# Kernel optimization log

Hardware: AMD Instinct MI355X
Metric: run time of the kernel (lower is better)

Reference implementation:

```python
import jax, jax.numpy as jnp
from jax import lax
import numpy as np

D_MODEL = 1024
BATCH = 2
SEQ = 16384
DEPTH = 2
DEC_BATCH = 4
DEC_SEQ = 4096

GRID_W = 64
N_MEM = 256
EPS = 1e-6
CONV_W = 1024
CONV_K = 3
NA_HEADS = 16
NA_HEAD_DIM = 64
NA_W = NA_HEADS * NA_HEAD_DIM
NA_WIN_ROWS = 8
NA_WIN_COLS = 16
LRU_W = 1024
LRU_BLOCKS = 8
LRU_BW = LRU_W // LRU_BLOCKS
LRU_CONV_K = 4
LRU_C = 8.0
SGU_W = 1024
SGU_GROUPS = 8
SGU_GD = SGU_W // SGU_GROUPS
SGU_CHUNK = 128
MEM_HEADS = 4
MEM_HEAD_DIM = 128
MEM_W = MEM_HEADS * MEM_HEAD_DIM
N_EVEN = (DEPTH + 1) // 2
N_ODD = DEPTH // 2
EVEN_SIZES = (CONV_W, CONV_W, CONV_W, CONV_W, NA_W, NA_W, NA_W, NA_W, MEM_W, MEM_W)
ODD_SIZES = (LRU_W, LRU_W, SGU_W, SGU_W, SGU_W, MEM_W, MEM_W)
EVEN_IN = sum(EVEN_SIZES)
ODD_IN = sum(ODD_SIZES)
EVEN_OUT = CONV_W + NA_W + MEM_W
ODD_OUT = LRU_W + SGU_W + MEM_W


def rmsnorm(x, g):
    xf = x.astype(jnp.float32)
    y = xf * lax.rsqrt(jnp.mean(xf * xf, axis=-1, keepdims=True) + EPS)
    return (y * g.astype(jnp.float32)).astype(x.dtype)


def split_cols(z, sizes):
    idx = [int(s) for s in np.cumsum(sizes)[:-1]]
    return jnp.split(z, idx, axis=-1)


def depthwise_conv(x, w, b, pad_left):
    K = w.shape[0]
    T = x.shape[1]
    xp = jnp.pad(x, ((0, 0), (pad_left, K - 1 - pad_left), (0, 0)))
    y = b
    for j in range(K):
        y = y + w[j] * xp[:, j:j + T]
    return y


def neighbourhood_attention(q, k, v, rpb):
    Bsz, T, H, Dh = q.shape
    rows = T // GRID_W
    wr = min(NA_WIN_ROWS, rows)
    qg = q.reshape(Bsz, rows, GRID_W, H, Dh) * (Dh ** -0.5)
    kg = k.reshape(Bsz, rows, GRID_W, H, Dh)
    vg = v.reshape(Bsz, rows, GRID_W, H, Dh)
    col = jnp.arange(GRID_W)
    cstart = jnp.clip(col - NA_WIN_COLS // 2, 0, GRID_W - NA_WIN_COLS)
    col_ok = (col[None, :] >= cstart[:, None]) & (col[None, :] < cstart[:, None] + NA_WIN_COLS)
    dc_idx = jnp.clip(col[None, :] - col[:, None], -(NA_WIN_COLS - 1), NA_WIN_COLS - 1) + NA_WIN_COLS - 1
    rpb32 = rpb.astype(jnp.float32)

    def row_block(r):
        rstart = jnp.clip(r - wr // 2, 0, rows - wr)
        k_blk = lax.dynamic_slice_in_dim(kg, rstart, wr, axis=1)
        v_blk = lax.dynamic_slice_in_dim(vg, rstart, wr, axis=1)
        q_r = lax.dynamic_index_in_dim(qg, r, axis=1, keepdims=False)
        s = jnp.einsum('bchd,bwkhd->bhcwk', q_r, k_blk).astype(jnp.float32)
        dr_idx = rstart + jnp.arange(wr) - r + NA_WIN_ROWS - 1
        bias = rpb32[:, dr_idx[None, :, None], dc_idx[:, None, :]]
        s = jnp.where(col_ok[None, None, :, None, :], s + bias[None], -jnp.inf)
        p = jax.nn.softmax(s, axis=(-2, -1)).astype(v.dtype)
        return jnp.einsum('bhcwk,bwkhd->bchd', p, v_blk)

    out = lax.map(row_block, jnp.arange(rows))
    return jnp.moveaxis(out, 0, 1).reshape(Bsz, T, H * Dh)


def memory_attention(q, mem_k, mem_v):
    Bsz, T = q.shape[:2]
    s = jnp.einsum('bthd,bmhd->bhtm', q, mem_k).astype(jnp.float32) * (MEM_HEAD_DIM ** -0.5)
    p = jax.nn.softmax(s, axis=-1).astype(q.dtype)
    return jnp.einsum('bhtm,bmhd->bthd', p, mem_v).reshape(Bsz, T, MEM_W)


def lru_combine(c1, c2):
    a1, b1 = c1
    a2, b2 = c2
    return a1 * a2, a2 * b1 + b2


def rglru_direction(xc, wa, ba, wi, bi, lam, reverse):
    Bsz, T, _ = xc.shape
    xb = xc.reshape(Bsz, T, LRU_BLOCKS, LRU_BW)
    r = jax.nn.sigmoid(jnp.einsum('btni,nij->btnj', xb, wa.astype(jnp.float32)).reshape(Bsz, T, LRU_W) + ba.astype(jnp.float32))
    i = jax.nn.sigmoid(jnp.einsum('btni,nij->btnj', xb, wi.astype(jnp.float32)).reshape(Bsz, T, LRU_W) + bi.astype(jnp.float32))
    log_a = -LRU_C * r * jax.nn.softplus(-lam.astype(jnp.float32))
    a = jnp.exp(log_a)
    b = jnp.sqrt(-jnp.expm1(2.0 * log_a)) * (i * xc)
    _, h = lax.associative_scan(lru_combine, (a, b), axis=1, reverse=reverse)
    return h


def spatial_gating(u, v, g, ws, bs):
    Bsz, T, _ = v.shape
    vn = rmsnorm(v, g).reshape(Bsz, T // SGU_CHUNK, SGU_CHUNK, SGU_GROUPS, SGU_GD)
    mixed = jnp.einsum('gpq,bnqgd->bnpgd', ws, vn) + bs.T[None, None, :, :, None]
    return u * mixed.reshape(Bsz, T, SGU_W)


def even_mixer(h, mem_k, mem_v, w_in, conv_w, conv_b, rpb, w_out):
    Bsz, T, _ = h.shape
    bg, cg, xv, ga, q, k, v, gb, qm, gm = split_cols(h @ w_in, EVEN_SIZES)
    ya = bg * depthwise_conv(cg * xv, conv_w, conv_b, CONV_K // 2) * jax.nn.silu(ga)
    hs = (Bsz, T, NA_HEADS, NA_HEAD_DIM)
    yb = neighbourhood_attention(q.reshape(hs), k.reshape(hs), v.reshape(hs), rpb) * jax.nn.silu(gb)
    ym = memory_attention(qm.reshape(Bsz, T, MEM_HEADS, MEM_HEAD_DIM), mem_k, mem_v) * jax.nn.silu(gm)
    return jnp.concatenate([ya, yb, ym], axis=-1) @ w_out


def odd_mixer(h, mem_k, mem_v, w_in, conv_w, conv_b, lru_wa, lru_ba, lru_wi, lru_bi, lru_lam,
              sgu_g, sgu_w, sgu_b, w_out):
    Bsz, T, _ = h.shape
    xr, gc, u, v, gd, qm, gm = split_cols(h @ w_in, ODD_SIZES)
    xc = depthwise_conv(xr, conv_w, conv_b, LRU_CONV_K // 2).astype(jnp.float32)
    hc = (rglru_direction(xc, lru_wa[0], lru_ba[0], lru_wi[0], lru_bi[0], lru_lam[0], False)
          + rglru_direction(xc, lru_wa[1], lru_ba[1], lru_wi[1], lru_bi[1], lru_lam[1], True))
    yc = hc.astype(h.dtype) * jax.nn.silu(gc)
    yd = spatial_gating(u, v, sgu_g, sgu_w, sgu_b) * jax.nn.silu(gd)
    ym = memory_attention(qm.reshape(Bsz, T, MEM_HEADS, MEM_HEAD_DIM), mem_k, mem_v) * jax.nn.silu(gm)
    return jnp.concatenate([yc, yd, ym], axis=-1) @ w_out


def trunk(x, mem, norm_g, mem_norm_g, w_mem_kv, ev_w_in, ev_conv_w, ev_conv_b, ev_rpb, ev_w_out,
          od_w_in, od_conv_w, od_conv_b, od_lru_wa, od_lru_ba, od_lru_wi, od_lru_bi, od_lru_lam,
          od_sgu_g, od_sgu_w, od_sgu_b, od_w_out, final_g):
    Bsz, n_mem, _ = mem.shape
    for layer in range(DEPTH):
        mk, mv = split_cols(rmsnorm(mem, mem_norm_g[layer]) @ w_mem_kv[layer], (MEM_W, MEM_W))
        mk = mk.reshape(Bsz, n_mem, MEM_HEADS, MEM_HEAD_DIM)
        mv = mv.reshape(Bsz, n_mem, MEM_HEADS, MEM_HEAD_DIM)
        h = rmsnorm(x, norm_g[layer])
        if layer % 2 == 0:
            e = layer // 2
            x = x + even_mixer(h, mk, mv, ev_w_in[e], ev_conv_w[e], ev_conv_b[e], ev_rpb[e], ev_w_out[e])
        else:
            o = layer // 2
            x = x + odd_mixer(h, mk, mv, od_w_in[o], od_conv_w[o], od_conv_b[o], od_lru_wa[o], od_lru_ba[o],
                              od_lru_wi[o], od_lru_bi[o], od_lru_lam[o], od_sgu_g[o], od_sgu_w[o], od_sgu_b[o],
                              od_w_out[o])
    return rmsnorm(x, final_g)


def setup_inputs(seed: int = 0) -> dict:
    key = jax.random.key(seed)
    ks = jax.random.split(key, 32)
    f32 = jnp.float32

    def nrm(k, shape, scale):
        return jax.random.normal(k, shape, f32) * scale

    a0 = jax.random.uniform(ks[20], (N_ODD, 2, LRU_W), f32, minval=0.9, maxval=0.999)
    return {
        "x_prompt": nrm(ks[0], (BATCH, SEQ, D_MODEL), 1.0),
        "x_sample": nrm(ks[1], (DEC_BATCH, DEC_SEQ, D_MODEL), 1.0),
        "mem_prompt": nrm(ks[2], (BATCH, N_MEM, D_MODEL), 1.0),
        "mem_sample": nrm(ks[3], (DEC_BATCH, N_MEM, D_MODEL), 1.0),
        "norm_g": 1.0 + nrm(ks[4], (DEPTH, D_MODEL), 0.01),
        "mem_norm_g": 1.0 + nrm(ks[5], (DEPTH, D_MODEL), 0.01),
        "w_mem_kv": nrm(ks[6], (DEPTH, D_MODEL, 2 * MEM_W), D_MODEL ** -0.5),
        "ev_w_in": nrm(ks[7], (N_EVEN, D_MODEL, EVEN_IN), D_MODEL ** -0.5),
        "ev_conv_w": nrm(ks[8], (N_EVEN, CONV_K, CONV_W), CONV_K ** -0.5),
        "ev_conv_b": nrm(ks[9], (N_EVEN, CONV_W), 0.01),
        "ev_rpb": nrm(ks[10], (N_EVEN, NA_HEADS, 2 * NA_WIN_ROWS - 1, 2 * NA_WIN_COLS - 1), 0.1),
        "ev_w_out": nrm(ks[11], (N_EVEN, EVEN_OUT, D_MODEL), EVEN_OUT ** -0.5),
        "od_w_in": nrm(ks[12], (N_ODD, D_MODEL, ODD_IN), D_MODEL ** -0.5),
        "od_conv_w": nrm(ks[13], (N_ODD, LRU_CONV_K, LRU_W), LRU_CONV_K ** -0.5),
        "od_conv_b": nrm(ks[14], (N_ODD, LRU_W), 0.01),
        "od_lru_wa": nrm(ks[15], (N_ODD, 2, LRU_BLOCKS, LRU_BW, LRU_BW), LRU_BW ** -0.5),
        "od_lru_ba": nrm(ks[16], (N_ODD, 2, LRU_W), 0.1),
        "od_lru_wi": nrm(ks[17], (N_ODD, 2, LRU_BLOCKS, LRU_BW, LRU_BW), LRU_BW ** -0.5),
        "od_lru_bi": nrm(ks[18], (N_ODD, 2, LRU_W), 0.1),
        "od_lru_lam": jnp.log(a0) - jnp.log1p(-a0),
        "od_sgu_g": 1.0 + nrm(ks[21], (N_ODD, SGU_W), 0.01),
        "od_sgu_w": nrm(ks[22], (N_ODD, SGU_GROUPS, SGU_CHUNK, SGU_CHUNK), SGU_CHUNK ** -0.5),
        "od_sgu_b": 1.0 + nrm(ks[23], (N_ODD, SGU_GROUPS, SGU_CHUNK), 0.01),
        "od_w_out": nrm(ks[24], (N_ODD, ODD_OUT, D_MODEL), ODD_OUT ** -0.5),
        "final_g": 1.0 + nrm(ks[25], (D_MODEL,), 0.01),
    }


def reference(x_prompt, x_sample, mem_prompt, mem_sample, norm_g, mem_norm_g, w_mem_kv, ev_w_in, ev_conv_w,
              ev_conv_b, ev_rpb, ev_w_out, od_w_in, od_conv_w, od_conv_b, od_lru_wa, od_lru_ba, od_lru_wi,
              od_lru_bi, od_lru_lam, od_sgu_g, od_sgu_w, od_sgu_b, od_w_out, final_g):
    y_prompt = trunk(x_prompt, mem_prompt, norm_g, mem_norm_g, w_mem_kv, ev_w_in, ev_conv_w, ev_conv_b, ev_rpb,
                     ev_w_out, od_w_in, od_conv_w, od_conv_b, od_lru_wa, od_lru_ba, od_lru_wi, od_lru_bi,
                     od_lru_lam, od_sgu_g, od_sgu_w, od_sgu_b, od_w_out, final_g)
    y_sample = trunk(x_sample, mem_sample, norm_g, mem_norm_g, w_mem_kv, ev_w_in, ev_conv_w, ev_conv_b, ev_rpb,
                     ev_w_out, od_w_in, od_conv_w, od_conv_b, od_lru_wa, od_lru_ba, od_lru_wi, od_lru_bi,
                     od_lru_lam, od_sgu_g, od_sgu_w, od_sgu_b, od_w_out, final_g)
    return (y_prompt, y_sample)
```

## Files before the change

kernel.hip:

```cpp
#include <hip/hip_runtime.h>
#include <hip/hip_cooperative_groups.h>
#include <cstdio>
namespace cg = cooperative_groups;
namespace pg8 {
#define PG8_LAS __attribute__((address_space(3)))
typedef unsigned short bf16_t;
typedef short bf16x8 __attribute__((ext_vector_type(8)));
typedef float f32x4 __attribute__((ext_vector_type(4)));
typedef unsigned u32x4 __attribute__((ext_vector_type(4)));
constexpr int BM = 256, BK = 64, HALF = 128, HTB = HALF * BK * 2  , STAGE_BYTES = 8 * HTB, NXCD = 8, WGM = 8;

__host__ __device__ __forceinline__ int lds_byte(int r, int c) { const int st = (r >> 4) * 2 + (c >> 5), rr = r & 15, cc = c & 31, ob = rr * 64 + cc * 2; return st * 1024 + (ob ^ (((ob >> 9) & 1) << 5)); }
__host__ __device__ __forceinline__ void stage_rc(int b, int& R, int& C) { const int st = b / 1024, sb = b % 1024, swz = sb ^ (((sb >> 9) & 1) << 5); R = (st >> 1) * 16 + swz / 64; C = (st & 1) * 32 + (swz % 64) / 2; }
__host__ __device__ __forceinline__ int perm32(int rho) { const int n = rho >> 4, i = rho & 15; return 8 * (i >> 2) + 4 * n + (i & 3); }

struct Unit { int pm, pn; };
struct Gemm { const bf16_t* A; const bf16_t* Bt; int M, N, K; };

struct StaticOrder {
    int nM, nN, nwg, G, c;
    __host__ __device__ void init(int M, int N, int G_, int c_) { nM = M / BM; nN = N / BM; nwg = nM * nN; G = G_; c = c_; }
    __host__ __device__ bool next(int i, Unit& u) const {
        const long L = (long)i * G + c; if (L >= nwg) return false;
        int wgid = (int)L; { const int q = nwg / NXCD, r = nwg % NXCD, xcd = wgid % NXCD, off = wgid / NXCD; wgid = (xcd < r ? xcd * (q + 1) : r * (q + 1) + (xcd - r) * q) + off; }
        const int nig = WGM * nN, gid = wgid / nig, fm = gid * WGM, gsz = (nM - fm) < WGM ? (nM - fm) : WGM;
        u.pm = fm + ((wgid % nig) % gsz); u.pn = (wgid % nig) / gsz; return true;
    }
    __device__ __forceinline__ void a_ready(const Unit&) const {}
    __device__ __forceinline__ void done(const Unit&) const {}
};

struct SkipOrder : StaticOrder {
    int skip_from, skip_n;
    __device__ __forceinline__ bool next(int i, Unit& u) const {
        if (!StaticOrder::next(i, u)) return false;
        if (u.pn >= skip_from) u.pn += skip_n;
        return true;
    }
};

__device__ __forceinline__ unsigned cvt_pk_bf16(float lo, float hi) { unsigned r; asm volatile("v_cvt_pk_bf16_f32 %0, %1, %2" : "=v"(r) : "v"(lo), "v"(hi)); return r; }

struct EpiZ {
    static constexpr bool PERM = true, AFTER_DRAIN = false;
    bf16_t* O; int ldc; int skip_from, skip_n;
    __device__ __forceinline__ void operator()(const f32x4 (&acc)[2][2][4][2], const Unit& u, int wr, int wc, int fr, int fq) const {
        const int row0 = u.pm * BM + wr * 64 + fr; const int ct = (u.pn >= skip_from + skip_n) ? (u.pn - skip_n) : u.pn;
        const int col0 = ct * BM + wc * 32 + 8 * fq;
#pragma unroll
        for (int ai = 0; ai < 2; ++ai)
#pragma unroll
            for (int m = 0; m < 4; ++m) { bf16_t* rowp = O + (size_t)(row0 + ai * HALF + m * 16) * ldc + col0;
#pragma unroll
                for (int bj = 0; bj < 2; ++bj) { const f32x4 v0 = acc[ai][bj][m][0], v1 = acc[ai][bj][m][1];
                    u32x4 w; w.x = cvt_pk_bf16(v0[0], v0[1]); w.y = cvt_pk_bf16(v0[2], v0[3]); w.z = cvt_pk_bf16(v1[0], v1[1]); w.w = cvt_pk_bf16(v1[2], v1[3]);
                    *(u32x4*)(rowp + bj * HALF) = w; } }
    }
};
struct EpiRes {
    static constexpr bool PERM = false, AFTER_DRAIN = false;
    const float* xin; float* out;
    __device__ __forceinline__ void operator()(const f32x4 (&acc)[2][2][4][2], const Unit& u, int wr, int wc, int fr, int fq) const {
        const int row0 = u.pm * BM + wr * 64 + fr, col0 = u.pn * BM + wc * 32 + 4 * fq;
#pragma unroll
        for (int ai = 0; ai < 2; ++ai)
#pragma unroll
            for (int m = 0; m < 4; ++m) { const size_t ro = (size_t)(row0 + ai * HALF + m * 16) * 1024 + col0;
#pragma unroll
                for (int bj = 0; bj < 2; ++bj)
#pragma unroll
                    for (int n = 0; n < 2; ++n) { const f32x4 xv = *(const f32x4*)(xin + ro + bj * HALF + n * 16);
                        *(f32x4*)(out + ro + bj * HALF + n * 16) = acc[ai][bj][m][n] + xv; } }
    }
};

template <class Epi, class Sched>
__device__ __forceinline__ void gemm_phase(PG8_LAS unsigned char* lds, const Gemm g, const Sched& S, const Epi& E) {
    int tid = threadIdx.x; asm volatile("" : "+v"(tid));
    const int wid = __builtin_amdgcn_readfirstlane(tid >> 6), lane = tid & 63, wr = wid >> 2, wc = wid & 3, fr = lane & 15, fq = lane >> 4;
    const int K = g.K, nt = K / BK;
    const char* gA = (const char*)g.A; const char* gB = (const char*)g.Bt; asm volatile("" : "+s"(gA), "+s"(gB));
    unsigned voffA[2], voffB[2];
#pragma unroll
    for (int i = 0; i < 2; ++i) { int R, C; stage_rc(tid * 16 + i * 8192, R, C); const int Rb = Epi::PERM ? ((R & ~31) + perm32(R & 31)) : R;
        voffA[i] = (unsigned)(R * K + C) * 2u; voffB[i] = (unsigned)(Rb * K + C) * 2u; }
    const size_t kstep = (size_t)(BK * 2);
    const size_t hstep = (size_t)HALF * K * 2;
    const size_t tstep = 2 * hstep;
    const unsigned ldsw = (unsigned)wid * 1024u;
// ... 147 lines not shown
        } else {
            XB_SPIN(xb_ld(&bar[XB_XGEN(b.x)]) == gen, bar);
            __builtin_amdgcn_fence(__ATOMIC_ACQUIRE, "agent");
            asm volatile("s_waitcnt vmcnt(0)" ::: "memory");
        }
    }
    __syncthreads();
}

using pg8::bf16_t; using pg8::bf16x8; using pg8::f32x4;
typedef unsigned u32x2_t __attribute__((ext_vector_type(2)));
typedef unsigned u32x4_t __attribute__((ext_vector_type(4)));

constexpr int DM = 1024, SEG = 16384, LDZ = 8192, LDY = 2560;
constexpr float EPS = 1e-6f;
constexpr int LDS_BYTES = 131072 + 64;
constexpr size_t WS_WIN_E = 0;
constexpr size_t WS_WIN_O = WS_WIN_E + (size_t)9216 * 1024 * 2;
constexpr size_t WS_WOUT_E = WS_WIN_O + (size_t)6144 * 1024 * 2;
constexpr size_t WS_WOUT_O = WS_WOUT_E + (size_t)1024 * 2560 * 2;
constexpr size_t WS_WKV = WS_WOUT_O + (size_t)1024 * 2560 * 2;
constexpr size_t WS_LRUW = WS_WKV + (size_t)2 * 1024 * 1024 * 2;
constexpr size_t WS_SGUW = WS_LRUW + (size_t)2 * 2 * 8 * 128 * 128 * 2;
constexpr size_t WS_MEMN = WS_SGUW + (size_t)8 * 128 * 128 * 2;
constexpr size_t WS_MK = WS_MEMN + (size_t)2 * 1536 * 1024 * 2;
constexpr size_t WS_MVT = WS_MK + (size_t)2 * 1536 * 512 * 2;
constexpr size_t WS_H = WS_MVT + (size_t)2 * 512 * 1536 * 2;
constexpr size_t WS_Z = WS_H + (size_t)SEG * 1024 * 2;
constexpr size_t WS_VT = WS_Z + (size_t)SEG * LDZ * 2;
constexpr size_t WS_Y = WS_VT + (size_t)1024 * SEG * 2;
constexpr size_t WS_AGG = WS_Y + (size_t)SEG * LDY * 2;
constexpr size_t WS_CARRY = WS_AGG + (size_t)2 * 128 * 1024 * 2 * 4;
constexpr size_t WS_RSTD = WS_CARRY + (size_t)2 * 128 * 1024 * 4;
constexpr size_t WS_BAR = WS_RSTD + (size_t)SEG * 4;
constexpr size_t WS_END = WS_BAR + 16384;

struct Params { const float* in[25]; float* out; unsigned char* ws; };

__device__ __forceinline__ float bf2f(unsigned short b) { return __uint_as_float(((unsigned)b) << 16); }
__device__ __forceinline__ unsigned short f2bf(float f) { unsigned u = __float_as_uint(f); u += 0x7FFFu + ((u >> 16) & 1u); return (unsigned short)(u >> 16); }
__device__ __forceinline__ float bflo(unsigned w) { return __uint_as_float(w << 16); }
__device__ __forceinline__ float bfhi(unsigned w) { return __uint_as_float(w & 0xffff0000u); }
__device__ __forceinline__ unsigned pk2(float lo, float hi) { return pg8::cvt_pk_bf16(lo, hi); }
__device__ __forceinline__ float frcp(float x) { return __builtin_amdgcn_rcpf(x); }
__device__ __forceinline__ float silu(float x) { return x * frcp(1.0f + __expf(-x)); }
__device__ __forceinline__ float sigm(float x) { return frcp(1.0f + __expf(-x)); }
__device__ __forceinline__ float wave_sum(float v) {
#pragma unroll
    for (int o = 1; o < 64; o <<= 1) v += __shfl_xor(v, o);
    return v;
}
__device__ __forceinline__ f32x4 mfma16(bf16x8 a, bf16x8 b, f32x4 c) { return __builtin_amdgcn_mfma_f32_16x16x32_bf16(a, b, c, 0, 0, 0); }
__device__ __forceinline__ bf16x8 ld8(const bf16_t* p) { return *(const bf16x8*)p; }
__device__ __forceinline__ bf16x8 pack8(const float (&v)[8]) {
    u32x4_t w; w.x = pk2(v[0], v[1]); w.y = pk2(v[2], v[3]); w.z = pk2(v[4], v[5]); w.w = pk2(v[6], v[7]);
    return __builtin_bit_cast(bf16x8, w);
}

__device__ __forceinline__ void transpose_tile(const float* src, int R, int C, bf16_t* dst, int tile, float* lds) {
    const int ntc = C >> 6, tr = tile / ntc, tc = tile - tr * ntc, r0 = tr * 64, c0 = tc * 64;
    const int tx = threadIdx.x & 63, ty = threadIdx.x >> 6;
#pragma unroll
    for (int i = 0; i < 8; ++i) { const int r = ty + 8 * i; lds[r * 65 + tx] = src[(size_t)(r0 + r) * C + c0 + tx]; }
    __syncthreads();
#pragma unroll
    for (int i = 0; i < 8; ++i) { const int c = ty + 8 * i; dst[(size_t)(c0 + c) * R + r0 + tx] = f2bf(lds[tx * 65 + c]); }
    __syncthreads();
// ... 45 lines not shown
            const float cl = bb[2 * k] + w0[2 * k] * p0l + w1[2 * k] * p1l + w2[2 * k] * p2l;
            const float ch = bb[2 * k + 1] + w0[2 * k + 1] * p0h + w1[2 * k + 1] * p1h + w2[2 * k + 1] * p2h;
            o[2 * k] = bflo(bg[k]) * cl * silu(bflo(ga[k]));
            o[2 * k + 1] = bfhi(bg[k]) * ch * silu(bfhi(ga[k]));
        }
        u32x4_t w; w.x = pk2(o[0], o[1]); w.y = pk2(o[2], o[3]); w.z = pk2(o[4], o[5]); w.w = pk2(o[6], o[7]);
        *(u32x4_t*)(y + (size_t)t * LDY + c0) = w;
    }
}

__device__ __forceinline__ void conv_odd_item(const bf16_t* z, const float* cw, const float* cb, bf16_t* xc, int t, int T, int lane) {
    const int s = t & (T - 1);
#pragma unroll
    for (int half = 0; half < 2; ++half) {
        const int c0 = half * 512 + lane * 8;
        const bf16_t* zr = z + (size_t)t * LDZ + c0;
        float acc[8];
#pragma unroll
        for (int e = 0; e < 8; e += 4) { const f32x4 d = *(const f32x4*)(cb + c0 + e); acc[e] = d[0]; acc[e + 1] = d[1]; acc[e + 2] = d[2]; acc[e + 3] = d[3]; }
#pragma unroll
        for (int j = 0; j < 4; ++j) {
            const int sj = s + j - 2;
            if (sj >= 0 && sj < T) {
                const u32x4_t xv = *(const u32x4_t*)(zr + (ptrdiff_t)(j - 2) * LDZ);
                const f32x4 wa = *(const f32x4*)(cw + j * 1024 + c0), wb = *(const f32x4*)(cw + j * 1024 + c0 + 4);
                acc[0] += wa[0] * bflo(xv[0]); acc[1] += wa[1] * bfhi(xv[0]); acc[2] += wa[2] * bflo(xv[1]); acc[3] += wa[3] * bfhi(xv[1]);
                acc[4] += wb[0] * bflo(xv[2]); acc[5] += wb[1] * bfhi(xv[2]); acc[6] += wb[2] * bflo(xv[3]); acc[7] += wb[3] * bfhi(xv[3]);
            }
        }
        u32x4_t w; w.x = pk2(acc[0], acc[1]); w.y = pk2(acc[2], acc[3]); w.z = pk2(acc[4], acc[5]); w.w = pk2(acc[6], acc[7]);
        *(u32x4_t*)(xc + (size_t)t * 1024 + c0) = w;
    }
}
__device__ __forceinline__ void rstd_item(const bf16_t* vT, float* rstd, int tg, int lane) {
    const bf16_t* p = vT + tg * 64 + lane; float a0 = 0.f, a1 = 0.f, a2 = 0.f, a3 = 0.f;
#pragma unroll 4
    for (int c = 0; c < 1024; c += 4) {
        const float v0 = bf2f(p[(size_t)c * SEG]), v1 = bf2f(p[(size_t)(c + 1) * SEG]), v2 = bf2f(p[(size_t)(c + 2) * SEG]), v3 = bf2f(p[(size_t)(c + 3) * SEG]);
        a0 += v0 * v0; a1 += v1 * v1; a2 += v2 * v2; a3 += v3 * v3;
    }
    rstd[tg * 64 + lane] = __builtin_amdgcn_rsqf(((a0 + a1) + (a2 + a3)) * (1.0f / 1024.0f) + EPS);
}

__device__ __forceinline__ void na_item(const bf16_t* z, const bf16_t* vT, bf16_t* y, const float* rpb, int item, int T, int lane) {
    const int g = item & 3, h = (item >> 2) & 15, R = item >> 6;
    const int rows = T >> 6, seq = R / rows, r = R - seq * rows, seq_base = seq * T;
    int rstart = r - 4; rstart = rstart < 0 ? 0 : rstart; rstart = rstart > rows - 8 ? rows - 8 : rstart;
    const int wb = (g == 0) ? 0 : (g == 1) ? 8 : (g == 2) ? 24 : 32;
    const int fr = lane & 15, fq = lane >> 4;
    const bf16_t* qp = z + (size_t)(seq_base + r * 64 + g * 16 + fr) * LDZ + 4096 + h * 64 + fq * 8;
    const bf16x8 q0 = ld8(qp), q1 = ld8(qp + 32);
    const int kcolA = wb + (fr >> 2) * 8 + (fr & 3);
    const int qc = g * 16 + fr;
    int cstart = qc - 8; cstart = cstart < 0 ? 0 : cstart; cstart = cstart > 48 ? 48 : cstart;
    float s[8][8];
    float mx = -1e30f;
#pragma unroll
    for (int kr = 0; kr < 8; ++kr) {
        const bf16_t* kp = z + (size_t)(seq_base + (rstart + kr) * 64 + kcolA) * LDZ + 5120 + h * 64 + fq * 8;
        const bf16x8 k00 = ld8(kp), k01 = ld8(kp + 32), k10 = ld8(kp + 4 * LDZ), k11 = ld8(kp + 4 * LDZ + 32);
        f32x4 a0 = {0.f, 0.f, 0.f, 0.f}, a1 = {0.f, 0.f, 0.f, 0.f};
        a0 = mfma16(k00, q0, a0); a0 = mfma16(k01, q1, a0);
        a1 = mfma16(k10, q0, a1); a1 = mfma16(k11, q1, a1);
        const int dr = rstart + kr - r + 7;
        const float* bp = rpb + (h * 15 + dr) * 31 + 15;
#pragma unroll
        for (int e = 0; e < 8; ++e) {
            const int kc = wb + fq * 8 + e;
            const bool ok = (kc >= cstart) && (kc < cstart + 16);
            int dc = kc - qc; dc = dc < -15 ? -15 : dc; dc = dc > 15 ? 15 : dc;
            const float sc = (e < 4 ? a0[e & 3] : a1[e & 3]) * 0.125f + bp[dc];
            s[kr][e] = ok ? sc : -1e30f;
            mx = fmaxf(mx, s[kr][e]);
        }
    }
    mx = fmaxf(mx, __shfl_xor(mx, 16)); mx = fmaxf(mx, __shfl_xor(mx, 32));
    float sum = 0.f;
#pragma unroll
    for (int kr = 0; kr < 8; ++kr)
#pragma unroll
        for (int e = 0; e < 8; ++e) { const float p = __expf(s[kr][e] - mx); s[kr][e] = p; sum += p; }
    sum += __shfl_xor(sum, 16); sum += __shfl_xor(sum, 32);
    f32x4 o[4];
#pragma unroll
    for (int dt = 0; dt < 4; ++dt) o[dt] = (f32x4){0.f, 0.f, 0.f, 0.f};
#pragma unroll
    for (int kr = 0; kr < 8; ++kr) {
        const bf16x8 pf = pack8(s[kr]);
        const bf16_t* vp = vT + (size_t)(h * 64 + fr) * SEG + seq_base + (rstart + kr) * 64 + wb + fq * 8;
#pragma unroll
        for (int dt = 0; dt < 4; ++dt) o[dt] = mfma16(pf, ld8(vp + (size_t)dt * 16 * SEG), o[dt]);
    }
    const float inv = frcp(sum);
#pragma unroll
    for (int jj = 0; jj < 4; ++jj) {
        const float iv = __shfl(inv, fq * 4 + jj);
        const int tok = seq_base + r * 64 + g * 16 + fq * 4 + jj;
#pragma unroll
        for (int dt = 0; dt < 4; ++dt) {
            const int d = dt * 16 + fr;
            const float gb = bf2f(z[(size_t)tok * LDZ + 6144 + h * 64 + d]);
            y[(size_t)tok * LDY + 1024 + h * 64 + d] = f2bf(o[dt][jj] * iv * silu(gb));
        }
    }
}

__device__ __forceinline__ void mem_item(const bf16_t* z, int qcol, int gcol, const bf16_t* mk, const bf16_t* mvT, bf16_t* y, int item, int seg, int lane) {
    const int h = item & 3, tg = item >> 2, tok0 = tg * 16;
    const int mb = seg < 2 ? seg : 2 + (tok0 >> 12);
    const int fr = lane & 15, fq = lane >> 4;
    const bf16_t* qp = z + (size_t)(tok0 + fr) * LDZ + qcol + h * 128 + fq * 8;
    bf16x8 q[4];
#pragma unroll
    for (int ks = 0; ks < 4; ++ks) q[ks] = ld8(qp + ks * 32);
    const int mrowA = (fr >> 2) * 8 + (fr & 3);
    float s[8][8];
    float mx = -1e30f;
#pragma unroll
    for (int kb = 0; kb < 8; ++kb) {
        const bf16_t* kp = mk + (size_t)(mb * 256 + kb * 32 + mrowA) * 512 + h * 128 + fq * 8;
        f32x4 a0 = {0.f, 0.f, 0.f, 0.f}, a1 = {0.f, 0.f, 0.f, 0.f};
#pragma unroll
        for (int ks = 0; ks < 4; ++ks) { a0 = mfma16(ld8(kp + ks * 32), q[ks], a0); a1 = mfma16(ld8(kp + 4 * 512 + ks * 32), q[ks], a1); }
#pragma unroll
        for (int e = 0; e < 8; ++e) { s[kb][e] = (e < 4 ? a0[e & 3] : a1[e & 3]) * 0.08838834764831845f; mx = fmaxf(mx, s[kb][e]); }
    }
    mx = fmaxf(mx, __shfl_xor(mx, 16)); mx = fmaxf(mx, __shfl_xor(mx, 32));
    float sum = 0.f;
#pragma unroll
    for (int kb = 0; kb < 8; ++kb)
#pragma unroll
        for (int e = 0; e < 8; ++e) { const float p = __expf(s[kb][e] - mx); s[kb][e] = p; sum += p; }
    sum += __shfl_xor(sum, 16); sum += __shfl_xor(sum, 32);
    f32x4 o[8];
#pragma unroll
    for (int dt = 0; dt < 8; ++dt) o[dt] = (f32x4){0.f, 0.f, 0.f, 0.f};
#pragma unroll
    for (int kb = 0; kb < 8; ++kb) {
        const bf16x8 pf = pack8(s[kb]);
        const bf16_t* vp = mvT + (size_t)(h * 128 + fr) * 1536 + mb * 256 + kb * 32 + fq * 8;
#pragma unroll
        for (int dt = 0; dt < 8; ++dt) o[dt] = mfma16(pf, ld8(vp + (size_t)dt * 16 * 1536), o[dt]);
    }
    const float inv = frcp(sum);
#pragma unroll
    for (int jj = 0; jj < 4; ++jj) {
        const float iv = __shfl(inv, fq * 4 + jj);
        const int tok = tok0 + fq * 4 + jj;
#pragma unroll
        for (int dt = 0; dt < 8; ++dt) {
            const int d = dt * 16 + fr;
            const float gm = bf2f(z[(size_t)tok * LDZ + gcol + h * 128 + d]);
            y[(size_t)tok * LDY + 2048 + h * 128 + d] = f2bf(o[dt][jj] * iv * silu(gm));
        }
    }
}

template <int CTRL> __device__ __forceinline__ float dppf(float oldv, float src) {
    return __int_as_float(__builtin_amdgcn_update_dpp(__float_as_int(oldv), __float_as_int(src), CTRL, 0xf, 0xf, false));
}
template <int DIR> __device__ __forceinline__ void scan16(float& A, float& B) {
    constexpr int BASE = DIR == 0 ? 0x110 : 0x100;
    { const float ap = dppf<BASE + 1>(1.f, A), bp = dppf<BASE + 1>(0.f, B); B = A * bp + B; A = A * ap; }
    { const float ap = dppf<BASE + 2>(1.f, A), bp = dppf<BASE + 2>(0.f, B); B = A * bp + B; A = A * ap; }
    { const float ap = dppf<BASE + 4>(1.f, A), bp = dppf<BASE + 4>(0.f, B); B = A * bp + B; A = A * ap; }
    { const float ap = dppf<BASE + 8>(1.f, A), bp = dppf<BASE + 8>(0.f, B); B = A * bp + B; A = A * ap; }
}
struct LruW { bf16x8 Wa[4], Wi[4]; float ba[4], bi[4], c8[4]; };
template <int DIR, bool FINAL> __device__ __forceinline__ void lru_tile(const bf16_t* xc, const LruW& W, int tok, int blk, int ch4, int lane, float (&hin)[4], float (&arun)[4], float (&hout)[4]) {
    const int fq = lane >> 4;
    const bf16_t* xp = xc + (size_t)tok * 1024 + blk * 128 + fq * 8;
    f32x4 accR = {0.f, 0.f, 0.f, 0.f}, accI = {0.f, 0.f, 0.f, 0.f};
#pragma unroll
    for (int ks = 0; ks < 4; ++ks) { const bf16x8 X = ld8(xp + ks * 32); accR = mfma16(W.Wa[ks], X, accR); accI = mfma16(W.Wi[ks], X, accI); }
    const u32x2_t xr = *(const u32x2_t*)(xc + (size_t)tok * 1024 + ch4);
    const float xv[4] = {bflo(xr.x), bfhi(xr.x), bflo(xr.y), bfhi(xr.y)};
    const int src = (lane & 48) + (DIR == 0 ? 15 : 0);
#pragma unroll
    for (int jj = 0; jj < 4; ++jj) {
        const float rg = sigm(accR[jj] + W.ba[jj]), ig = sigm(accI[jj] + W.bi[jj]);
        const float la = W.c8[jj] * rg;
        float A = __expf(la);
        float B = __builtin_amdgcn_sqrtf(fmaxf(1.0f - A * A, 0.f)) * (ig * xv[jj]);
        scan16<DIR>(A, B);
        const float hval = A * hin[jj] + B;
        hout[jj] = hval;
        hin[jj] = __shfl(hval, src);
// ... 84 lines not shown
    const int ch4 = g * 128 + dd * 16 + fq * 4;
    const f32x4 g4 = *(const f32x4*)(sgu_g + ch4);
#pragma unroll
    for (int pt = 0; pt < 8; ++pt) {
        const int p = pt * 16 + fr;
        const bf16_t* bp = sguw + (size_t)(g * 128 + p) * 128 + fq * 8;
        f32x4 acc = {0.f, 0.f, 0.f, 0.f};
#pragma unroll
        for (int ks = 0; ks < 4; ++ks) acc = mfma16(Af[ks], ld8(bp + ks * 32), acc);
        const int tok = tokc + p;
        const float bsv = sgu_b[g * 128 + p];
        const u32x2_t ur = *(const u32x2_t*)(z + (size_t)tok * LDZ + 2048 + ch4), gr = *(const u32x2_t*)(z + (size_t)tok * LDZ + 3072 + ch4);
        const float uu[4] = {bflo(ur.x), bfhi(ur.x), bflo(ur.y), bfhi(ur.y)}, gd[4] = {bflo(gr.x), bfhi(gr.x), bflo(gr.y), bfhi(gr.y)};
        float o[4];
#pragma unroll
        for (int jj = 0; jj < 4; ++jj) o[jj] = uu[jj] * (acc[jj] * g4[jj] + bsv) * silu(gd[jj]);
        u32x2_t ow; ow.x = pk2(o[0], o[1]); ow.y = pk2(o[2], o[3]);
        *(u32x2_t*)(y + (size_t)tok * LDY + 1024 + ch4) = ow;
    }
}

__global__ void __launch_bounds__(512, 2) fwd_megakernel(Params P) {
    extern __shared__ __attribute__((aligned(16))) unsigned char shm[];
    cg::grid_group grid = cg::this_grid();
    PG8_LAS unsigned char* lds = (PG8_LAS unsigned char*)shm;
    const int G = gridDim.x, NW = G * 8;
#define FRESH_TID() int tid = threadIdx.x; asm volatile("" : "+v"(tid)); const int lane = tid & 63, wid = tid >> 6, gw = blockIdx.x * 8 + wid; (void)lane; (void)gw
    unsigned char* ws = P.ws;
    bf16_t* WIN_E = (bf16_t*)(ws + WS_WIN_E); bf16_t* WIN_O = (bf16_t*)(ws + WS_WIN_O);
    bf16_t* WOUT_E = (bf16_t*)(ws + WS_WOUT_E); bf16_t* WOUT_O = (bf16_t*)(ws + WS_WOUT_O);
    bf16_t* WKV = (bf16_t*)(ws + WS_WKV); bf16_t* LRUW = (bf16_t*)(ws + WS_LRUW); bf16_t* SGUW = (bf16_t*)(ws + WS_SGUW);
    bf16_t* MEMN = (bf16_t*)(ws + WS_MEMN); bf16_t* MK = (bf16_t*)(ws + WS_MK); bf16_t* MVT = (bf16_t*)(ws + WS_MVT);
    bf16_t* H = (bf16_t*)(ws + WS_H); bf16_t* Z = (bf16_t*)(ws + WS_Z); bf16_t* VT = (bf16_t*)(ws + WS_VT); bf16_t* Y = (bf16_t*)(ws + WS_Y);
    float* AGG = (float*)(ws + WS_AGG); float* CARRY = (float*)(ws + WS_CARRY); float* RSTD = (float*)(ws + WS_RSTD);

    unsigned* BAR = (unsigned*)(ws + WS_BAR);
    volatile LAS unsigned* xst = (volatile LAS unsigned*)(lds + 131072);
    {
        FRESH_TID();
        if (tid < 2) xst[tid] = 0u;
        if (blockIdx.x == 0) for (int i = tid; i < XCD_BAR_WORDS; i += 512) BAR[i] = 0u;
        float* scr = (float*)shm;
        constexpr int I0 = 16 * 144, I1 = 16 * 96, I2 = 40 * 16, I3 = 40 * 16, I4 = 256, I5 = 256, I6 = 64, I7 = 64;
        constexpr int NIT = I0 + I1 + I2 + I3 + I4 + I5 + I6 + I7;
        for (int it = blockIdx.x; it < NIT; it += G) {
            int r = it;
            if (r < I0) { transpose_tile(P.in[7], 1024, 9216, WIN_E, r, scr); continue; } r -= I0;
            if (r < I1) { transpose_tile(P.in[12], 1024, 6144, WIN_O, r, scr); continue; } r -= I1;
            if (r < I2) { transpose_tile(P.in[11], 2560, 1024, WOUT_E, r, scr); continue; } r -= I2;
            if (r < I3) { transpose_tile(P.in[23], 2560, 1024, WOUT_O, r, scr); continue; } r -= I3;
            if (r < I4) { transpose_tile(P.in[6], 1024, 1024, WKV, r, scr); continue; } r -= I4;
            if (r < I5) { transpose_tile(P.in[6] + (size_t)1024 * 1024, 1024, 1024, WKV + (size_t)1024 * 1024, r, scr); continue; } r -= I5;
            if (r < I6) { const int m = r >> 2; transpose_tile(P.in[15] + (size_t)m * 16384, 128, 128, LRUW + (size_t)m * 16384, r & 3, scr); continue; } r -= I6;
            { const int m = r >> 2; transpose_tile(P.in[17] + (size_t)m * 16384, 128, 128, LRUW + (size_t)(16 + m) * 16384, r & 3, scr); }
        }
        for (int i = blockIdx.x * 512 + tid; i < 8 * 128 * 128; i += G * 512) SGUW[i] = f2bf(P.in[21][i]);
        for (int it = gw; it < 2 * 1536; it += NW) {
            const int l = it / 1536, row = it - l * 1536;
            const float* src = row < 512 ? P.in[2] + (size_t)row * 1024 : P.in[3] + (size_t)(row - 512) * 1024;
            rms_row_bf16(src, P.in[5] + l * 1024, MEMN + ((size_t)l * 1536 + row) * 1024, lane);
        }
    }

    grid.sync();
    const XcdBarrier xb = xcd_barrier_post(BAR, xst);
    for (int seg = 0; seg < 3; ++seg) {
        const float* xin = seg < 2 ? P.in[0] + (size_t)seg * SEG * 1024 : P.in[1];
        float* xout = P.out + (size_t)seg * SEG * 1024;
        const int T = seg < 2 ? 16384 : 4096, nseq = seg < 2 ? 1 : 4;

        { FRESH_TID();
        for (int it = gw; it < SEG; it += NW) rms_row_bf16(xin + (size_t)it * 1024, P.in[4], H + (size_t)it * 1024, lane); }
        xcd_barrier(xb);

        {
            pg8::Gemm g; g.A = H; g.Bt = WIN_E; g.M = SEG; g.N = 8192; g.K = 1024;
            pg8::SkipOrder S; S.init(SEG, 8192, G, blockIdx.x); S.skip_from = 24; S.skip_n = 4;
            pg8::EpiZ E; E.O = Z; E.ldc = LDZ; E.skip_from = 24; E.skip_n = 4;
            pg8::gemm_phase(lds, g, S, E);
        }
        {
            pg8::Gemm g; g.A = WIN_E + (size_t)6144 * 1024; g.Bt = H; g.M = 1024; g.N = SEG; g.K = 1024;
            pg8::SkipOrder S; S.init(1024, SEG, G, blockIdx.x); S.skip_from = 1 << 20; S.skip_n = 0;
            pg8::EpiZ E; E.O = VT; E.ldc = SEG; E.skip_from = 1 << 20; E.skip_n = 0;
            pg8::gemm_phase(lds, g, S, E);
        }
        if (seg == 0) {
#pragma unroll 1
            for (int l = 0; l < 2; ++l) {
                {
                    pg8::Gemm g; g.A = MEMN + (size_t)l * 1536 * 1024; g.Bt = WKV + (size_t)l * 1024 * 1024; g.M = 1536; g.N = 512; g.K = 1024;
                    pg8::SkipOrder S; S.init(1536, 512, G, (blockIdx.x + G - (32 * l) % G) % G); S.skip_from = 1 << 20; S.skip_n = 0;
                    pg8::EpiZ E; E.O = MK + (size_t)l * 1536 * 512; E.ldc = 512; E.skip_from = 1 << 20; E.skip_n = 0;
                    pg8::gemm_phase(lds, g, S, E);
                }
                {
                    pg8::Gemm g; g.A = WKV + (size_t)l * 1024 * 1024 + (size_t)512 * 1024; g.Bt = MEMN + (size_t)l * 1536 * 1024; g.M = 512; g.N = 1536; g.K = 1024;
                    pg8::SkipOrder S; S.init(512, 1536, G, (blockIdx.x + G - (32 * l + 16) % G) % G); S.skip_from = 1 << 20; S.skip_n = 0;
                    pg8::EpiZ E; E.O = MVT + (size_t)l * 512 * 1536; E.ldc = 1536; E.skip_from = 1 << 20; E.skip_n = 0;
                    pg8::gemm_phase(lds, g, S, E);
                }
            }
        }
        xcd_barrier(xb);

        { FRESH_TID();
        for (int it = gw; it < 16384 + 4096 + 16384; it += NW) {
            if (it < 16384) na_item(Z, VT, Y, P.in[10], it, T, lane);
            else if (it < 16384 + 4096) mem_item(Z, 7168, 7680, MK, MVT, Y, it - 16384, seg, lane);
            else conv_even_item(Z, P.in[8], P.in[9], Y, it - 20480, T, lane);
        } }
        xcd_barrier(xb);

        {
            pg8::Gemm g; g.A = Y; g.Bt = WOUT_E; g.M = SEG; g.N = 1024; g.K = 2560;
            pg8::StaticOrder S; S.init(SEG, 1024, G, blockIdx.x);
            pg8::EpiRes E; E.xin = xin; E.out = xout;
            pg8::gemm_phase(lds, g, S, E);
        }
        xcd_barrier(xb);

        { FRESH_TID();
        for (int it = gw; it < SEG; it += NW) rms_row_bf16(xout + (size_t)it * 1024, P.in[4] + 1024, H + (size_t)it * 1024, lane); }
        xcd_barrier(xb);

        {
            pg8::Gemm g; g.A = H; g.Bt = WIN_O; g.M = SEG; g.N = 5120; g.K = 1024;
            pg8::SkipOrder S; S.init(SEG, 5120, G, blockIdx.x); S.skip_from = 12; S.skip_n = 4;
            pg8::EpiZ E; E.O = Z; E.ldc = LDZ; E.skip_from = 12; E.skip_n = 4;
            pg8::gemm_phase(lds, g, S, E);
        }
        {
            pg8::Gemm g; g.A = WIN_O + (size_t)3072 * 1024; g.Bt = H; g.M = 1024; g.N = SEG; g.K = 1024;
            pg8::SkipOrder S; S.init(1024, SEG, G, blockIdx.x); S.skip_from = 1 << 20; S.skip_n = 0;
            pg8::EpiZ E; E.O = VT; E.ldc = SEG; E.skip_from = 1 << 20; E.skip_n = 0;
            pg8::gemm_phase(lds, g, S, E);
        }
        xcd_barrier(xb);

        { FRESH_TID();
        for (int it = gw; it < SEG + 256; it += NW) {
            if (it < SEG) conv_odd_item(Z, P.in[13], P.in[14], H, it, T, lane);
            else rstd_item(VT, RSTD, it - SEG, lane);
        } }
        xcd_barrier(xb);

        { FRESH_TID();
        for (int it = gw; it < 8192 + 8192 + 4096; it += NW) {
            if (it < 8192) lru_item<false>(H, Z, LRUW, P.in[16], P.in[18], P.in[19], AGG, CARRY, Y, it, lane);
            else if (it < 16384) sgu_item(VT, RSTD, Z, SGUW, P.in[20], P.in[22], Y, it - 8192, lane);
            else mem_item(Z, 4096, 4608, MK + (size_t)1536 * 512, MVT + (size_t)512 * 1536, Y, it - 16384, seg, lane);
        } }
        xcd_barrier(xb);

        { FRESH_TID(); carry_phase(AGG, CARRY, nseq, blockIdx.x * 512 + tid, G * 512); }
        xcd_barrier(xb);

        { FRESH_TID();
        for (int it = gw; it < 8192; it += NW) lru_item<true>(H, Z, LRUW, P.in[16], P.in[18], P.in[19], AGG, CARRY, Y, it, lane); }
        xcd_barrier(xb);

        {
            pg8::Gemm g; g.A = Y; g.Bt = WOUT_O; g.M = SEG; g.N = 1024; g.K = 2560;
            pg8::StaticOrder S; S.init(SEG, 1024, G, blockIdx.x);
            pg8::EpiRes E; E.xin = xout; E.out = xout;
            pg8::gemm_phase(lds, g, S, E);
        }
        xcd_barrier(xb);

        { FRESH_TID();
        for (int it = gw; it < SEG; it += NW) rms_row_f32(xout + (size_t)it * 1024, P.in[24], lane); }
    }
}

extern "C" void kernel_launch(void* const* d_in, const int* in_sizes, int n_in, void* d_out, int out_size, void* d_ws, size_t ws_size, hipStream_t stream) {
    static int grid_blocks = 0;
// ... 19 lines not shown
```

Before: 5.180 ms.

## Fuse SGU column sum-of-squares into VT GEMM epilogue; transpose attention PV MFMA

```diff
diff --git a/kernel.hip b/kernel.hip
--- a/kernel.hip
+++ b/kernel.hip
@@ -43,7 +43,7 @@
 
 struct EpiZ {
     static constexpr bool PERM = true, AFTER_DRAIN = false;
-    bf16_t* O; int ldc; int skip_from, skip_n;
+    bf16_t* O; int ldc; int skip_from, skip_n; float* colsq; int colsq_ld;
     __device__ __forceinline__ void operator()(const f32x4 (&acc)[2][2][4][2], const Unit& u, int wr, int wc, int fr, int fq) const {
         const int row0 = u.pm * BM + wr * 64 + fr; const int ct = (u.pn >= skip_from + skip_n) ? (u.pn - skip_n) : u.pn;
         const int col0 = ct * BM + wc * 32 + 8 * fq;
@@ -55,6 +55,21 @@
                 for (int bj = 0; bj < 2; ++bj) { const f32x4 v0 = acc[ai][bj][m][0], v1 = acc[ai][bj][m][1];
                     u32x4 w; w.x = cvt_pk_bf16(v0[0], v0[1]); w.y = cvt_pk_bf16(v0[2], v0[3]); w.z = cvt_pk_bf16(v1[0], v1[1]); w.w = cvt_pk_bf16(v1[2], v1[3]);
                     *(u32x4*)(rowp + bj * HALF) = w; } }
+        if (colsq) {
+#pragma unroll
+            for (int bj = 0; bj < 2; ++bj)
+#pragma unroll
+                for (int n = 0; n < 2; ++n) {
+                    f32x4 ss = {0.f, 0.f, 0.f, 0.f};
+#pragma unroll
+                    for (int ai = 0; ai < 2; ++ai)
+#pragma unroll
+                        for (int m = 0; m < 4; ++m) ss += acc[ai][bj][m][n] * acc[ai][bj][m][n];
+#pragma unroll
+                    for (int o = 1; o < 16; o <<= 1) { ss[0] += __shfl_xor(ss[0], o); ss[1] += __shfl_xor(ss[1], o); ss[2] += __shfl_xor(ss[2], o); ss[3] += __shfl_xor(ss[3], o); }
+                    if (fr == 0) *(f32x4*)(colsq + (size_t)(2 * u.pm + wr) * colsq_ld + ct * BM + bj * HALF + wc * 32 + 8 * fq + 4 * n) = ss;
+                }
+        }
     }
 };
 struct EpiRes {
@@ -268,7 +283,8 @@
 constexpr size_t WS_AGG = WS_Y + (size_t)SEG * LDY * 2;
 constexpr size_t WS_CARRY = WS_AGG + (size_t)2 * 128 * 1024 * 2 * 4;
 constexpr size_t WS_RSTD = WS_CARRY + (size_t)2 * 128 * 1024 * 4;
-constexpr size_t WS_BAR = WS_RSTD + (size_t)SEG * 4;
+constexpr size_t WS_PART = WS_RSTD + (size_t)SEG * 4;
+constexpr size_t WS_BAR = WS_PART + (size_t)8 * SEG * 4;
 constexpr size_t WS_END = WS_BAR + 16384;
 
 struct Params { const float* in[25]; float* out; unsigned char* ws; };
@@ -380,14 +396,11 @@
         *(u32x4_t*)(xc + (size_t)t * 1024 + c0) = w;
     }
 }
-__device__ __forceinline__ void rstd_item(const bf16_t* vT, float* rstd, int tg, int lane) {
-    const bf16_t* p = vT + tg * 64 + lane; float a0 = 0.f, a1 = 0.f, a2 = 0.f, a3 = 0.f;
-#pragma unroll 4
-    for (int c = 0; c < 1024; c += 4) {
-        const float v0 = bf2f(p[(size_t)c * SEG]), v1 = bf2f(p[(size_t)(c + 1) * SEG]), v2 = bf2f(p[(size_t)(c + 2) * SEG]), v3 = bf2f(p[(size_t)(c + 3) * SEG]);
-        a0 += v0 * v0; a1 += v1 * v1; a2 += v2 * v2; a3 += v3 * v3;
-    }
-    rstd[tg * 64 + lane] = __builtin_amdgcn_rsqf(((a0 + a1) + (a2 + a3)) * (1.0f / 1024.0f) + EPS);
+__device__ __forceinline__ void rstd_item(const float* part, float* rstd, int tg, int lane) {
+    const float* p = part + tg * 64 + lane; float s = 0.f;
+#pragma unroll
+    for (int i = 0; i < 8; ++i) s += p[(size_t)i * SEG];
+    rstd[tg * 64 + lane] = __builtin_amdgcn_rsqf(s * (1.0f / 1024.0f) + EPS);
 }
 
 __device__ __forceinline__ void na_item(const bf16_t* z, const bf16_t* vT, bf16_t* y, const float* rpb, int item, int T, int lane) {
@@ -437,19 +450,18 @@
         const bf16x8 pf = pack8(s[kr]);
         const bf16_t* vp = vT + (size_t)(h * 64 + fr) * SEG + seq_base + (rstart + kr) * 64 + wb + fq * 8;
 #pragma unroll
-        for (int dt = 0; dt < 4; ++dt) o[dt] = mfma16(pf, ld8(vp + (size_t)dt * 16 * SEG), o[dt]);
+        for (int dt = 0; dt < 4; ++dt) o[dt] = mfma16(ld8(vp + (size_t)dt * 16 * SEG), pf, o[dt]);
     }
     const float inv = frcp(sum);
-#pragma unroll
-    for (int jj = 0; jj < 4; ++jj) {
-        const float iv = __shfl(inv, fq * 4 + jj);
-        const int tok = seq_base + r * 64 + g * 16 + fq * 4 + jj;
-#pragma unroll
-        for (int dt = 0; dt < 4; ++dt) {
-            const int d = dt * 16 + fr;
-            const float gb = bf2f(z[(size_t)tok * LDZ + 6144 + h * 64 + d]);
-            y[(size_t)tok * LDY + 1024 + h * 64 + d] = f2bf(o[dt][jj] * iv * silu(gb));
-        }
+    const int tok = seq_base + r * 64 + g * 16 + fr;
+#pragma unroll
+    for (int dt = 0; dt < 4; ++dt) {
+        const int d4 = dt * 16 + fq * 4;
+        const u32x2_t gr = *(const u32x2_t*)(z + (size_t)tok * LDZ + 6144 + h * 64 + d4);
+        u32x2_t ow;
+        ow.x = pk2(o[dt][0] * inv * silu(bflo(gr.x)), o[dt][1] * inv * silu(bfhi(gr.x)));
+        ow.y = pk2(o[dt][2] * inv * silu(bflo(gr.y)), o[dt][3] * inv * silu(bfhi(gr.y)));
+        *(u32x2_t*)(y + (size_t)tok * LDY + 1024 + h * 64 + d4) = ow;
     }
 }
 
@@ -488,19 +500,18 @@
         const bf16x8 pf = pack8(s[kb]);
         const bf16_t* vp = mvT + (size_t)(h * 128 + fr) * 1536 + mb * 256 + kb * 32 + fq * 8;
 #pragma unroll
-        for (int dt = 0; dt < 8; ++dt) o[dt] = mfma16(pf, ld8(vp + (size_t)dt * 16 * 1536), o[dt]);
+        for (int dt = 0; dt < 8; ++dt) o[dt] = mfma16(ld8(vp + (size_t)dt * 16 * 1536), pf, o[dt]);
     }
     const float inv = frcp(sum);
-#pragma unroll
-    for (int jj = 0; jj < 4; ++jj) {
-        const float iv = __shfl(inv, fq * 4 + jj);
-        const int tok = tok0 + fq * 4 + jj;
-#pragma unroll
-        for (int dt = 0; dt < 8; ++dt) {
-            const int d = dt * 16 + fr;
-            const float gm = bf2f(z[(size_t)tok * LDZ + gcol + h * 128 + d]);
-            y[(size_t)tok * LDY + 2048 + h * 128 + d] = f2bf(o[dt][jj] * iv * silu(gm));
-        }
+    const int tok = tok0 + fr;
+#pragma unroll
+    for (int dt = 0; dt < 8; ++dt) {
+        const int d4 = dt * 16 + fq * 4;
+        const u32x2_t gr = *(const u32x2_t*)(z + (size_t)tok * LDZ + gcol + h * 128 + d4);
+        u32x2_t ow;
+        ow.x = pk2(o[dt][0] * inv * silu(bflo(gr.x)), o[dt][1] * inv * silu(bfhi(gr.x)));
+        ow.y = pk2(o[dt][2] * inv * silu(bflo(gr.y)), o[dt][3] * inv * silu(bfhi(gr.y)));
+        *(u32x2_t*)(y + (size_t)tok * LDY + 2048 + h * 128 + d4) = ow;
     }
 }
 
@@ -651,7 +662,7 @@
     bf16_t* WKV = (bf16_t*)(ws + WS_WKV); bf16_t* LRUW = (bf16_t*)(ws + WS_LRUW); bf16_t* SGUW = (bf16_t*)(ws + WS_SGUW);
     bf16_t* MEMN = (bf16_t*)(ws + WS_MEMN); bf16_t* MK = (bf16_t*)(ws + WS_MK); bf16_t* MVT = (bf16_t*)(ws + WS_MVT);
     bf16_t* H = (bf16_t*)(ws + WS_H); bf16_t* Z = (bf16_t*)(ws + WS_Z); bf16_t* VT = (bf16_t*)(ws + WS_VT); bf16_t* Y = (bf16_t*)(ws + WS_Y);
-    float* AGG = (float*)(ws + WS_AGG); float* CARRY = (float*)(ws + WS_CARRY); float* RSTD = (float*)(ws + WS_RSTD);
+    float* AGG = (float*)(ws + WS_AGG); float* CARRY = (float*)(ws + WS_CARRY); float* RSTD = (float*)(ws + WS_RSTD); float* PART = (float*)(ws + WS_PART);
 
     unsigned* BAR = (unsigned*)(ws + WS_BAR);
     volatile LAS unsigned* xst = (volatile LAS unsigned*)(lds + 131072);
@@ -695,13 +706,13 @@
         {
             pg8::Gemm g; g.A = H; g.Bt = WIN_E; g.M = SEG; g.N = 8192; g.K = 1024;
             pg8::SkipOrder S; S.init(SEG, 8192, G, blockIdx.x); S.skip_from = 24; S.skip_n = 4;
-            pg8::EpiZ E; E.O = Z; E.ldc = LDZ; E.skip_from = 24; E.skip_n = 4;
+            pg8::EpiZ E; E.O = Z; E.ldc = LDZ; E.skip_from = 24; E.skip_n = 4; E.colsq = nullptr; E.colsq_ld = 0;
             pg8::gemm_phase(lds, g, S, E);
         }
         {
             pg8::Gemm g; g.A = WIN_E + (size_t)6144 * 1024; g.Bt = H; g.M = 1024; g.N = SEG; g.K = 1024;
             pg8::SkipOrder S; S.init(1024, SEG, G, blockIdx.x); S.skip_from = 1 << 20; S.skip_n = 0;
-            pg8::EpiZ E; E.O = VT; E.ldc = SEG; E.skip_from = 1 << 20; E.skip_n = 0;
+            pg8::EpiZ E; E.O = VT; E.ldc = SEG; E.skip_from = 1 << 20; E.skip_n = 0; E.colsq = nullptr; E.colsq_ld = 0;
             pg8::gemm_phase(lds, g, S, E);
         }
         if (seg == 0) {
@@ -710,13 +721,13 @@
                 {
                     pg8::Gemm g; g.A = MEMN + (size_t)l * 1536 * 1024; g.Bt = WKV + (size_t)l * 1024 * 1024; g.M = 1536; g.N = 512; g.K = 1024;
                     pg8::SkipOrder S; S.init(1536, 512, G, (blockIdx.x + G - (32 * l) % G) % G); S.skip_from = 1 << 20; S.skip_n = 0;
-                    pg8::EpiZ E; E.O = MK + (size_t)l * 1536 * 512; E.ldc = 512; E.skip_from = 1 << 20; E.skip_n = 0;
+                    pg8::EpiZ E; E.O = MK + (size_t)l * 1536 * 512; E.ldc = 512; E.skip_from = 1 << 20; E.skip_n = 0; E.colsq = nullptr; E.colsq_ld = 0;
                     pg8::gemm_phase(lds, g, S, E);
                 }
                 {
                     pg8::Gemm g; g.A = WKV + (size_t)l * 1024 * 1024 + (size_t)512 * 1024; g.Bt = MEMN + (size_t)l * 1536 * 1024; g.M = 512; g.N = 1536; g.K = 1024;
                     pg8::SkipOrder S; S.init(512, 1536, G, (blockIdx.x + G - (32 * l + 16) % G) % G); S.skip_from = 1 << 20; S.skip_n = 0;
-                    pg8::EpiZ E; E.O = MVT + (size_t)l * 512 * 1536; E.ldc = 1536; E.skip_from = 1 << 20; E.skip_n = 0;
+                    pg8::EpiZ E; E.O = MVT + (size_t)l * 512 * 1536; E.ldc = 1536; E.skip_from = 1 << 20; E.skip_n = 0; E.colsq = nullptr; E.colsq_ld = 0;
                     pg8::gemm_phase(lds, g, S, E);
                 }
             }
@@ -746,13 +757,13 @@
         {
             pg8::Gemm g; g.A = H; g.Bt = WIN_O; g.M = SEG; g.N = 5120; g.K = 1024;
             pg8::SkipOrder S; S.init(SEG, 5120, G, blockIdx.x); S.skip_from = 12; S.skip_n = 4;
-            pg8::EpiZ E; E.O = Z; E.ldc = LDZ; E.skip_from = 12; E.skip_n = 4;
+            pg8::EpiZ E; E.O = Z; E.ldc = LDZ; E.skip_from = 12; E.skip_n = 4; E.colsq = nullptr; E.colsq_ld = 0;
             pg8::gemm_phase(lds, g, S, E);
         }
         {
             pg8::Gemm g; g.A = WIN_O + (size_t)3072 * 1024; g.Bt = H; g.M = 1024; g.N = SEG; g.K = 1024;
             pg8::SkipOrder S; S.init(1024, SEG, G, blockIdx.x); S.skip_from = 1 << 20; S.skip_n = 0;
-            pg8::EpiZ E; E.O = VT; E.ldc = SEG; E.skip_from = 1 << 20; E.skip_n = 0;
+            pg8::EpiZ E; E.O = VT; E.ldc = SEG; E.skip_from = 1 << 20; E.skip_n = 0; E.colsq = PART; E.colsq_ld = SEG;
             pg8::gemm_phase(lds, g, S, E);
         }
         xcd_barrier(xb);
@@ -760,7 +771,7 @@
         { FRESH_TID();
         for (int it = gw; it < SEG + 256; it += NW) {
             if (it < SEG) conv_odd_item(Z, P.in[13], P.in[14], H, it, T, lane);
-            else rstd_item(VT, RSTD, it - SEG, lane);
+            else rstd_item(PART, RSTD, it - SEG, lane);
         } }
         xcd_barrier(xb);
 
```

Result: faster. 4.741 ms (-8.5%).
